# Kernel optimization log

Measured on AMD Instinct MI355X. Metric: run time of the kernel, lower is better.

## Reference

```python
import jax, jax.numpy as jnp
from jax import lax
import numpy as np

D_MODEL = 1024
BATCH = 16
SEQ = 256
DEPTH = 1
DEC_BATCH = 2
DEC_SEQ = 1024

GRID_W = 64
D_MIX = D_MODEL
D_A = D_MIX // 2
D_B = D_MIX - D_A
H_A = 4
H_B = 4
DV_A = D_A // H_A
DK_A = DV_A // 2
DV_B = D_B // H_B
DK_B = DV_B // 2
R_ALPHA = 16
TAU_GLA = 16.0
CONV_K = 3
CHUNK = 64
D_FF = 4 * D_MODEL
EPS = 1e-6
SPLIT_SIZES = (H_A * DK_A, H_A * DK_A, D_A, D_A, 2 * R_ALPHA,
               H_B * DK_B, H_B * DK_B, D_B, D_B, 4 * H_B)
D_IN = sum(SPLIT_SIZES)


def rmsnorm(x, w):
    x32 = x.astype(jnp.float32)
    y = x32 * lax.rsqrt(jnp.mean(x32 * x32, axis=-1, keepdims=True) + EPS)
    return (y * w.astype(jnp.float32)).astype(x.dtype)


def head_rmsnorm(o, w):
    y = o * lax.rsqrt(jnp.mean(o * o, axis=-1, keepdims=True) + EPS)
    B, T, H, dv = o.shape
    return y.reshape(B, T, H * dv) * w.astype(jnp.float32)


def rev(a):
    return jnp.flip(a, axis=1)


def to_chunks(a):
    B, T, H = a.shape[:3]
    N = T // CHUNK
    if a.ndim == 4:
        return a.reshape(B, N, CHUNK, H, a.shape[-1]).transpose(1, 0, 3, 2, 4)
    return a.reshape(B, N, CHUNK, H).transpose(1, 0, 3, 2)


def from_chunks(o):
    N, B, H, L, d = o.shape
    return o.transpose(1, 0, 3, 2, 4).reshape(B, N * L, H, d)


def grid_dwconv(u, w, rows):
    B, T, C = u.shape
    img = u.reshape(B, rows, T // rows, C)
    out = lax.conv_general_dilated(img, w[:, :, None, :].astype(u.dtype), window_strides=(1, 1), padding='SAME',
                                   dimension_numbers=('NHWC', 'HWIO', 'NHWC'), feature_group_count=C)
    return out.reshape(B, T, C)


def gla_scan(q, k, v, g, S0):
    mask = jnp.tril(jnp.ones((CHUNK, CHUNK), dtype=bool))

    def step(S, inp):
        qc, kc, vc, gc = inp
        b = jnp.cumsum(gc, axis=2)
        diff = jnp.where(mask[:, :, None], b[:, :, :, None, :] - b[:, :, None, :, :], -jnp.inf)
        scores = jnp.einsum('bhtd,bhsd,bhtsd->bhts', qc, kc, jnp.exp(diff))
        o = jnp.einsum('bhts,bhsv->bhtv', scores, vc) + jnp.einsum('bhtd,bhdv->bhtv', qc * jnp.exp(b), S)
        bL = b[:, :, -1]
        S = jnp.exp(bL)[..., None] * S + jnp.einsum('bhsd,bhsv->bhdv', kc * jnp.exp(bL[:, :, None] - b), vc)
        return S, o

    S, o = lax.scan(step, S0.astype(jnp.float32), (to_chunks(q), to_chunks(k), to_chunks(v), to_chunks(g)))
    return from_chunks(o), S


def mlstm_scan(q, k, v, ig, lf, C0, n0, m0):
    mask = jnp.tril(jnp.ones((CHUNK, CHUNK), dtype=bool))

    def step(carry, inp):
        C, n, m = carry
        qc, kc, vc, ic, fc = inp
        F = jnp.cumsum(fc, axis=-1)
        D = jnp.where(mask, F[..., :, None] - F[..., None, :] + ic[..., None, :], -jnp.inf)
        inter = F + m[..., None]
        mt = jnp.maximum(inter, jnp.max(D, axis=-1))
        w_inter = jnp.exp(inter - mt)
        s = jnp.einsum('bhtd,bhsd->bhts', qc, kc) * jnp.exp(D - mt[..., None])
        num = jnp.einsum('bhts,bhsv->bhtv', s, vc) + w_inter[..., None] * jnp.einsum('bhtd,bhdv->bhtv', qc, C)
        den = jnp.sum(s, axis=-1) + w_inter * jnp.einsum('bhtd,bhd->bht', qc, n)
        h = num / jnp.maximum(jnp.abs(den), jnp.exp(-mt))[..., None]
        FL = F[..., -1]
        m_new = mt[..., -1]
        a = jnp.exp(FL + m - m_new)
        wk = jnp.exp(FL[..., None] - F + ic - m_new[..., None])
        C = a[..., None, None] * C + jnp.einsum('bhs,bhsd,bhsv->bhdv', wk, kc, vc)
        n = a[..., None] * n + jnp.einsum('bhs,bhsd->bhd', wk, kc)
        return (C, n, m_new), h

    f32 = jnp.float32
    (C, n, m), h = lax.scan(step, (C0.astype(f32), n0.astype(f32), m0.astype(f32)),
                            (to_chunks(q), to_chunks(k), to_chunks(v), to_chunks(ig), to_chunks(lf)))
    return from_chunks(h), C, n, m


def mixer(h, rows, S_gla, C_m, n_m, m_m, w_in, w_alpha2, b_alpha, b_mgate, conv_w, gnorm_a_w, gnorm_b_w, w_out):
    f32 = jnp.float32
    B, T, _ = h.shape
    z = h @ w_in
    qa, ka, va, ga, ra, qb, kb, vb, ob, gb = jnp.split(z, np.cumsum(SPLIT_SIZES)[:-1].tolist(), axis=-1)
    qa = qa.astype(f32).reshape(B, T, H_A, DK_A) * (DK_A ** -0.5)
    ka = ka.astype(f32).reshape(B, T, H_A, DK_A)
    va = va.astype(f32).reshape(B, T, H_A, DV_A)
    ra = ra.astype(f32).reshape(B, T, 2, R_ALPHA)
    loga = jax.nn.log_sigmoid(jnp.einsum('btzr,zrk->btzk', ra, w_alpha2.astype(f32)) + b_alpha.astype(f32)) / TAU_GLA
    loga = loga.reshape(B, T, 2, H_A, DK_A)
    oa_f, Sa_f = gla_scan(qa, ka, va, loga[:, :, 0], S_gla[:, 0])
    oa_b, Sa_b = gla_scan(rev(qa), rev(ka), rev(va), rev(loga[:, :, 1]), S_gla[:, 1])
    out_a = head_rmsnorm(oa_f + rev(oa_b), gnorm_a_w) * jax.nn.silu(ga.astype(f32))
    qk = jax.nn.silu(grid_dwconv(jnp.concatenate([qb, kb], axis=-1), conv_w, rows)).astype(f32)
    qb, kb = jnp.split(qk, 2, axis=-1)
    qb = qb.reshape(B, T, H_B, DK_B) * (DK_B ** -0.5)
    kb = kb.reshape(B, T, H_B, DK_B)
    vb = vb.astype(f32).reshape(B, T, H_B, DV_B)
    gates = gb.astype(f32).reshape(B, T, 4, H_B) + b_mgate.astype(f32)
    hb_f, C_f, n_f, m_f = mlstm_scan(qb, kb, vb, gates[:, :, 0], jax.nn.log_sigmoid(gates[:, :, 1]),
                                     C_m[:, 0], n_m[:, 0], m_m[:, 0])
    hb_b, C_b, n_b, m_b = mlstm_scan(rev(qb), rev(kb), rev(vb), rev(gates[:, :, 2]),
                                     rev(jax.nn.log_sigmoid(gates[:, :, 3])), C_m[:, 1], n_m[:, 1], m_m[:, 1])
    out_b = head_rmsnorm(hb_f + rev(hb_b), gnorm_b_w) * jax.nn.sigmoid(ob.astype(f32))
    out = jnp.concatenate([out_a, out_b], axis=-1).astype(h.dtype) @ w_out
    new_states = (jnp.stack([Sa_f, Sa_b], axis=1), jnp.stack([C_f, C_b], axis=1),
                  jnp.stack([n_f, n_b], axis=1), jnp.stack([m_f, m_b], axis=1))
    return out, new_states


def block(x, cond, rows, states, w_ada, b_ada, norm1_w, norm2_w, mix_params, w_ff1, w_ff2):
    mod = (jax.nn.silu(cond) @ w_ada + b_ada)[:, None, :]
    sh1, sc1, g1, sh2, sc2, g2 = jnp.split(mod.astype(x.dtype), 6, axis=-1)
    h = rmsnorm(x, norm1_w) * (1 + sc1) + sh1
    y, new_states = mixer(h, rows, *states, *mix_params)
    x = x + g1 * y
    h = rmsnorm(x, norm2_w) * (1 + sc2) + sh2
    x = x + g2 * (jnp.square(jax.nn.relu(h @ w_ff1)) @ w_ff2)
    return x, new_states


def setup_inputs(seed: int = 0) -> dict:
    key = jax.random.key(seed)
    ks = jax.random.split(key, 24)
    f32 = jnp.float32

    def nrm(k, shape, scale):
        return jax.random.normal(k, shape, f32) * scale

    gate_offset = jnp.array([0.0, 3.0, 0.0, 3.0], f32)[None, :, None]
    return {
        "x_prompt": nrm(ks[0], (BATCH, SEQ, D_MODEL), 1.0),
        "x_sample": nrm(ks[1], (DEC_BATCH, DEC_SEQ, D_MODEL), 1.0),
        "c": nrm(ks[2], (DEC_BATCH, D_MODEL), 1.0),
        "state_gla": nrm(ks[3], (DEC_BATCH, DEPTH, 2, H_A, DK_A, DV_A), 0.5),
        "state_mlstm_C": nrm(ks[4], (DEC_BATCH, DEPTH, 2, H_B, DK_B, DV_B), 0.5),
        "state_mlstm_n": jnp.abs(nrm(ks[5], (DEC_BATCH, DEPTH, 2, H_B, DK_B), 0.5)),
        "state_mlstm_m": nrm(ks[6], (DEC_BATCH, DEPTH, 2, H_B), 0.5),
        "c_ctx": nrm(ks[7], (D_MODEL,), 1.0),
        "w_ada": nrm(ks[8], (DEPTH, D_MODEL, 6 * D_MODEL), 0.5 * D_MODEL ** -0.5),
        "b_ada": nrm(ks[9], (DEPTH, 6 * D_MODEL), 0.02),
        "norm1_w": 1.0 + nrm(ks[10], (DEPTH, D_MODEL), 0.02),
        "norm2_w": 1.0 + nrm(ks[11], (DEPTH, D_MODEL), 0.02),
        "w_in": nrm(ks[12], (DEPTH, D_MODEL, D_IN), D_MODEL ** -0.5),
        "w_alpha2": nrm(ks[13], (DEPTH, 2, R_ALPHA, H_A * DK_A), R_ALPHA ** -0.5),
        "b_alpha": nrm(ks[14], (DEPTH, 2, H_A * DK_A), 0.1),
        "b_mgate": gate_offset + nrm(ks[15], (DEPTH, 4, H_B), 0.1),
        "conv_w": nrm(ks[16], (DEPTH, CONV_K, CONV_K, 2 * H_B * DK_B), 1.0 / CONV_K),
        "gnorm_a_w": 1.0 + nrm(ks[17], (DEPTH, D_A), 0.02),
        "gnorm_b_w": 1.0 + nrm(ks[18], (DEPTH, D_B), 0.02),
        "w_out": nrm(ks[19], (DEPTH, D_MIX, D_MODEL), D_MIX ** -0.5),
        "w_ff1": nrm(ks[20], (DEPTH, D_MODEL, D_FF), D_MODEL ** -0.5),
        "w_ff2": nrm(ks[21], (DEPTH, D_FF, D_MODEL), D_FF ** -0.5),
        "final_norm_w": 1.0 + nrm(ks[22], (D_MODEL,), 0.02),
    }


def reference(x_prompt, x_sample, c, state_gla, state_mlstm_C, state_mlstm_n, state_mlstm_m, c_ctx,
              w_ada, b_ada, norm1_w, norm2_w, w_in, w_alpha2, b_alpha, b_mgate, conv_w,
              gnorm_a_w, gnorm_b_w, w_out, w_ff1, w_ff2, final_norm_w):
    f32 = jnp.float32
    Bp = x_prompt.shape[0]
    rows_lat = x_sample.shape[1] // GRID_W
    zero_states = (jnp.zeros((Bp, 2, H_A, DK_A, DV_A), f32), jnp.zeros((Bp, 2, H_B, DK_B, DV_B), f32),
                   jnp.zeros((Bp, 2, H_B, DK_B), f32), jnp.zeros((Bp, 2, H_B), f32))
    xp = x_prompt
    xs = x_sample
    s_gla, s_C, s_n, s_m = [], [], [], []
    for l in range(DEPTH):
        mix_params = (w_in[l], w_alpha2[l], b_alpha[l], b_mgate[l], conv_w[l], gnorm_a_w[l], gnorm_b_w[l], w_out[l])
        xp, ctx_states = block(xp, c_ctx[None, :], 1, zero_states, w_ada[l], b_ada[l], norm1_w[l], norm2_w[l],
                               mix_params, w_ff1[l], w_ff2[l])
        s_gla.append(ctx_states[0]); s_C.append(ctx_states[1]); s_n.append(ctx_states[2]); s_m.append(ctx_states[3])
        cached = (state_gla[:, l], state_mlstm_C[:, l], state_mlstm_n[:, l], state_mlstm_m[:, l])
        xs, _ = block(xs, c, rows_lat, cached, w_ada[l], b_ada[l], norm1_w[l], norm2_w[l],
                      mix_params, w_ff1[l], w_ff2[l])
    y_prompt = rmsnorm(xp, final_norm_w)
    y_sample = rmsnorm(xs, final_norm_w)
    dt = x_prompt.dtype
    new_state_gla = jnp.stack(s_gla, axis=1).astype(dt)
    new_state_mlstm_C = jnp.stack(s_C, axis=1).astype(dt)
    new_state_mlstm_n = jnp.stack(s_n, axis=1).astype(dt)
    new_state_mlstm_m = jnp.stack(s_m, axis=1).astype(dt)
    return (y_prompt, y_sample, new_state_gla, new_state_mlstm_C, new_state_mlstm_n, new_state_mlstm_m)
```

## Files before the change

kernel.hip:

```cpp
#include <hip/hip_runtime.h>
#include <hip/hip_cooperative_groups.h>
#include <cstdio>
#include <cstdint>
namespace cg = cooperative_groups;

#define LAS __attribute__((address_space(3)))
typedef unsigned short bf16_t;
typedef short bf16x8 __attribute__((ext_vector_type(8)));
typedef float f32x4 __attribute__((ext_vector_type(4)));
typedef unsigned u32x4 __attribute__((ext_vector_type(4)));
typedef unsigned u32x2 __attribute__((ext_vector_type(2)));

constexpr int DM = 1024, NTOK = 6144, NPR = 4096, DIN = 3120, LDZ = 3328, DFF = 4096;
constexpr int QA = 0, KA = 256, VA = 512, GA = 1024, RA = 1536, QB = 1568, KB = 1824, VB = 2080, OB = 2592, GB = 3104;
constexpr int NWAVES = 8, NTHR = 512;
constexpr float EPS = 1e-6f;

constexpr size_t WS_MOD = 0;
constexpr size_t WS_BAR = 73728;
constexpr size_t WS_ZERO_BYTES = 73728 + 5504 * 4;
constexpr size_t WS_WIN = 131072;
constexpr size_t WS_WOUT = WS_WIN + (size_t)LDZ * DM * 2;
constexpr size_t WS_W1 = WS_WOUT + (size_t)DM * DM * 2;
constexpr size_t WS_W2 = WS_W1 + (size_t)DFF * DM * 2;
constexpr size_t WS_XN = WS_W2 + (size_t)DFF * DM * 2;
constexpr size_t WS_Z = WS_XN + (size_t)NTOK * DM * 2;
constexpr size_t WS_MIX = WS_Z + (size_t)NTOK * LDZ * 2;
constexpr size_t WS_X1 = WS_MIX + (size_t)NTOK * DM * 2;
constexpr size_t WS_X2B = WS_X1 + (size_t)NTOK * DM * 4;
constexpr size_t WS_U = WS_X2B + (size_t)NTOK * DM * 4;
constexpr size_t WS_VEC = WS_U + (size_t)NTOK * DFF * 2;
constexpr size_t WS_STW = WS_VEC + (size_t)1536 * 256 * 4;
constexpr size_t WS_QK = WS_STW + (size_t)1536 * 8192 * 2;
constexpr size_t WS_END = WS_QK + (size_t)1536 * 8192 * 2;

#ifndef DUP
#define DUP 0
#endif
constexpr int LDS_BYTES = 132 * 1024;

struct Args {
    const float* x_prompt; const float* x_sample; const float* c; const float* st_gla; const float* st_C; const float* st_n; const float* st_m; const float* c_ctx;
    const float* w_ada; const float* b_ada; const float* norm1_w; const float* norm2_w; const float* w_in; const float* w_alpha2; const float* b_alpha; const float* b_mgate;
    const float* conv_w; const float* gnorm_a_w; const float* gnorm_b_w; const float* w_out; const float* w_ff1; const float* w_ff2; const float* final_norm_w;
    float* out; unsigned char* ws;
};

__device__ __forceinline__ int fresh_tid() { int t = threadIdx.x; asm volatile("" : "+v"(t)); return t; }
__device__ __forceinline__ float bflo(unsigned w) { return __uint_as_float(w << 16); }
__device__ __forceinline__ float bfhi(unsigned w) { return __uint_as_float(w & 0xffff0000u); }
typedef __bf16 bf16x2v_ __attribute__((ext_vector_type(2)));
typedef float f32x2v_ __attribute__((ext_vector_type(2)));
__device__ __forceinline__ unsigned cvt_pk_bf16(float lo, float hi) { const f32x2v_ f = {lo, hi}; const bf16x2v_ b = __builtin_convertvector(f, bf16x2v_); return __builtin_bit_cast(unsigned, b); }
__device__ __forceinline__ bf16_t f2bf1(float x) { return (bf16_t)(cvt_pk_bf16(x, x) & 0xffffu); }
__device__ __forceinline__ float logsig(float x) { return fminf(x, 0.f) - __logf(1.f + __expf(-fabsf(x))); }
__device__ __forceinline__ float sigmoidf_(float x) { return 1.f / (1.f + __expf(-x)); }
__device__ __forceinline__ float siluf_(float x) { return x / (1.f + __expf(-x)); }
__device__ __forceinline__ float wave_sum(float v) {
#pragma unroll
    for (int o = 1; o < 64; o <<= 1) v += __shfl_xor(v, o);
    return v;
}
__device__ __forceinline__ float scan_sum(float v, int lane, int rev) {
#pragma unroll
    for (int o = 1; o < 64; o <<= 1) {
        const float t = rev ? __shfl_down(v, o) : __shfl_up(v, o);
        const bool ok = rev ? (lane + o < 64) : (lane >= o);
        v += ok ? t : 0.f;
    }
    return v;
}
__device__ __forceinline__ float scan_max(float v, int lane, int rev) {
#pragma unroll
    for (int o = 1; o < 64; o <<= 1) {
        const float t = rev ? __shfl_down(v, o) : __shfl_up(v, o);
        const bool ok = rev ? (lane + o < 64) : (lane >= o);
        v = ok ? fmaxf(v, t) : v;
    }
    return v;
}
__device__ __forceinline__ void unpack8(const u32x4 a, float (&f)[8]) {
    f[0] = bflo(a.x); f[1] = bfhi(a.x); f[2] = bflo(a.y); f[3] = bfhi(a.y); f[4] = bflo(a.z); f[5] = bfhi(a.z); f[6] = bflo(a.w); f[7] = bfhi(a.w);
}
__device__ __forceinline__ u32x4 pack8(const float (&f)[8]) {
    u32x4 o; o.x = cvt_pk_bf16(f[0], f[1]); o.y = cvt_pk_bf16(f[2], f[3]); o.z = cvt_pk_bf16(f[4], f[5]); o.w = cvt_pk_bf16(f[6], f[7]); return o;
}

// ... 34 lines not shown
}
__device__ __forceinline__ void xcd_barrier(const XcdBarrier& b) {
    asm volatile("s_waitcnt vmcnt(0)" ::: "memory");
    __syncthreads();
    if (threadIdx.x == 0) {
        unsigned* bar = b.bar;
        __builtin_amdgcn_s_waitcnt(0);
        unsigned nloc = b.st[0], nx = b.st[1];
        if (nloc == 0u) { xcd_barrier_complete(bar, b.x, nloc, nx); b.st[0] = nloc; b.st[1] = nx; }
        const unsigned old = xb_add(&bar[XB_XSUB(b.x)], 1u);
        const unsigned gen = old / nloc;
        if (old + 1u == (gen + 1u) * nloc) {
            __builtin_amdgcn_fence(__ATOMIC_RELEASE, "agent");
            asm volatile("s_waitcnt vmcnt(0)" ::: "memory");
            const unsigned og = xb_add(&bar[XB_TOP], 1u);
            const unsigned tg = og / nx;
            if (og + 1u == (tg + 1u) * nx) xb_add(&bar[XB_TOPGEN], 1u);
            else XB_SPIN(xb_ld(&bar[XB_TOPGEN]) == tg, bar);
            __builtin_amdgcn_fence(__ATOMIC_ACQUIRE, "agent");
            xb_add(&bar[XB_XGEN(b.x)], 1u);
            asm volatile("s_waitcnt vmcnt(0)" ::: "memory");
        } else {
            XB_SPIN(xb_ld(&bar[XB_XGEN(b.x)]) == gen, bar);
            __builtin_amdgcn_fence(__ATOMIC_ACQUIRE, "agent");
            asm volatile("s_waitcnt vmcnt(0)" ::: "memory");
        }
    }
    __syncthreads();
}

__device__ __forceinline__ void xcd_local_barrier(const XcdBarrier& b) {
    asm volatile("s_waitcnt vmcnt(0)" ::: "memory");
    __syncthreads();
    if (threadIdx.x == 0) {
        unsigned* bar = b.bar;
        __builtin_amdgcn_s_waitcnt(0);
        const unsigned nloc = b.st[0];
        const unsigned old = xb_add(&bar[XB_LSUB(b.x)], 1u);
        const unsigned gen = old / nloc;
        if (old + 1u == (gen + 1u) * nloc) xb_add(&bar[XB_LGEN(b.x)], 1u);
        else XB_SPIN(xb_ld(&bar[XB_LGEN(b.x)]) == gen, bar);
        __builtin_amdgcn_fence(__ATOMIC_ACQUIRE, "agent");
        asm volatile("s_waitcnt vmcnt(0)" ::: "memory");
    }
    __syncthreads();
}

namespace pg8 {
constexpr int BM = 256, BK = 64, HALF = 128, HTB = HALF * BK * 2, STAGE_BYTES = 8 * HTB, NXCD = 8, WGM = 8;
__host__ __device__ __forceinline__ int lds_byte(int r, int c) { const int st = (r >> 4) * 2 + (c >> 5), rr = r & 15, cc = c & 31, ob = rr * 64 + cc * 2; return st * 1024 + (ob ^ (((ob >> 9) & 1) << 5)); }
__host__ __device__ __forceinline__ void stage_rc(int b, int& R, int& C) { const int st = b / 1024, sb = b % 1024, swz = sb ^ (((sb >> 9) & 1) << 5); R = (st >> 1) * 16 + swz / 64; C = (st & 1) * 32 + (swz % 64) / 2; }
__host__ __device__ __forceinline__ int perm32(int rho) { const int n = rho >> 4, i = rho & 15; return 8 * (i >> 2) + 4 * n + (i & 3); }

struct Unit { int pm, pn, ks; };
struct Gemm { const bf16_t* A; const bf16_t* Bt; int lda, ldb, K; };

struct Order {
    int nM, nN, nmn, ntot, G, c, aff, ks_;
    __device__ void init(int M, int N, int KS, int G_, int c_) { nM = M / BM; nN = N / BM; nmn = nM * nN; ntot = nmn * KS; G = G_; c = c_; ks_ = KS; aff = (G_ == 256 && nM == 24) ? 1 : 0; }
    __device__ bool next(int i, Unit& u) const {
        int pm, pn, ks;
        if (aff) {
            const int x = c & 7, li = c >> 3, per = nN * ks_, e = li + 32 * i;
            if (e >= 3 * per) return false;
            const int r = e / 3, q = e - 3 * r;
            pm = 3 * x + q; pn = r / ks_; ks = r - pn * ks_;
        } else {
            const int L = i * G + c; if (L >= ntot) return false;
            ks = L / nmn; int wgid = L - ks * nmn;
            { const int q = nmn / NXCD, r = nmn % NXCD, xcd = wgid % NXCD, off = wgid / NXCD; wgid = (xcd < r ? xcd * (q + 1) : r * (q + 1) + (xcd - r) * q) + off; }
            const int nig = WGM * nN, gid = wgid / nig, fm = gid * WGM, gsz = (nM - fm) < WGM ? (nM - fm) : WGM;
            pm = fm + ((wgid % nig) % gsz); pn = (wgid % nig) / gsz;
        }
        u.pm = pm; u.pn = pn; u.ks = ks; return true;
    }
};

template <int ACT  > struct EpiBf16 {
    static constexpr bool PERM = true;
    bf16_t* O; int ldc;
    __device__ __forceinline__ void operator()(const f32x4 (&acc)[2][2][4][2], const Unit& u, int wr, int wc, int fr, int fq) const {
        const int row0 = u.pm * BM + wr * 64 + fr, col0 = u.pn * BM + wc * 32 + 8 * fq;
#pragma unroll
        for (int ai = 0; ai < 2; ++ai)
#pragma unroll
            for (int m = 0; m < 4; ++m) { bf16_t* rowp = O + (size_t)(row0 + ai * HALF + m * 16) * ldc + col0;
#pragma unroll
                for (int bj = 0; bj < 2; ++bj) { f32x4 v0 = acc[ai][bj][m][0], v1 = acc[ai][bj][m][1];
                    if (ACT == 1) {
#pragma unroll
                        for (int j = 0; j < 4; ++j) { const float a = fmaxf(v0[j], 0.f), b = fmaxf(v1[j], 0.f); v0[j] = a * a; v1[j] = b * b; } }
                    u32x4 w; w.x = cvt_pk_bf16(v0[0], v0[1]); w.y = cvt_pk_bf16(v0[2], v0[3]); w.z = cvt_pk_bf16(v1[0], v1[1]); w.w = cvt_pk_bf16(v1[2], v1[3]);
                    *(u32x4*)(rowp + bj * HALF) = w; } }
    }
};
struct EpiRes {
    static constexpr bool PERM = false;
    const float* xp; const float* xs;
    float* o0; float* o1;
    const float* mod; const float* bada; int goff; int mode;
    __device__ __forceinline__ void operator()(const f32x4 (&acc)[2][2][4][2], const Unit& u, int wr, int wc, int fr, int fq) const {
        const int row0 = u.pm * BM + wr * 64 + fr, col0 = u.pn * BM + wc * 32 + 4 * fq;
        const int cond = u.pm < 16 ? 0 : 1 + ((u.pm - 16) >> 2);
        f32x4 gv[2][2];
#pragma unroll
        for (int bj = 0; bj < 2; ++bj)
#pragma unroll
            for (int n = 0; n < 2; ++n) gv[bj][n] = *(const f32x4*)(mod + cond * 6144 + goff + col0 + bj * HALF + n * 16) + *(const f32x4*)(bada + goff + col0 + bj * HALF + n * 16);
        float* outb = (u.ks == 0) ? o0 : o1;
#pragma unroll
        for (int ai = 0; ai < 2; ++ai)
#pragma unroll
            for (int m = 0; m < 4; ++m) { const int r = row0 + ai * HALF + m * 16;
                const float* bp = nullptr;
                if (mode == 0) bp = (r < NPR ? xp + (size_t)r * DM : xs + (size_t)(r - NPR) * DM) + col0;
                else if (u.ks == 0) bp = o0 + (size_t)r * DM + col0;
                float* op = outb + (size_t)r * DM + col0;
#pragma unroll
                for (int bj = 0; bj < 2; ++bj)
#pragma unroll
                    for (int n = 0; n < 2; ++n) { f32x4 v = gv[bj][n] * acc[ai][bj][m][n]; if (bp) v += *(const f32x4*)(bp + bj * HALF + n * 16); *(f32x4*)(op + bj * HALF + n * 16) = v; } }
    }
};

template <class Epi>
__device__ __forceinline__ void gemm_phase(LAS unsigned char* lds, const Gemm g, const Order& S, const Epi& E) {
    const int tid = fresh_tid(), wid = __builtin_amdgcn_readfirstlane(tid >> 6), lane = tid & 63, wr = wid >> 2, wc = wid & 3, fr = lane & 15, fq = lane >> 4;
    const int nt = g.K / BK;
    unsigned voffA[2], voffB[2];
#pragma unroll
    for (int i = 0; i < 2; ++i) { int R, C; stage_rc(tid * 16 + i * 8192, R, C); const int Rb = Epi::PERM ? ((R & ~31) + perm32(R & 31)) : R;
        voffA[i] = (unsigned)(R * g.lda + C) * 2u; voffB[i] = (unsigned)(Rb * g.ldb + C) * 2u; }
    const size_t kstep = (size_t)(BK * 2);
    const size_t hstepA = (size_t)HALF * g.lda * 2, hstepB = (size_t)HALF * g.ldb * 2;
    const size_t tstepA = 2 * hstepA, tstepB = 2 * hstepB;
    const unsigned ldsw = (unsigned)wid * 1024u;
    const int aoff = lds_byte(wr * 64 + fr, fq * 8), boff = lds_byte(wc * 32 + fr, fq * 8);
#define PG8_SA(b, h) (((b) * 2 + (h)) * HTB)
#define PG8_SB(b, h) ((4 + (b) * 2 + (h)) * HTB)
// ... 116 lines not shown

__device__ __forceinline__ void stage_vT(const bf16_t* zr, int vcol0, LAS bf16_t* VT, int w, int l) {
    const u32x4* vp = (const u32x4*)(zr + vcol0 + 16 * w);
    const u32x4 a = vp[0], b = vp[1];
    LAS bf16_t* vt = VT + (16 * w) * LROW + l;
    vt[0 * LROW] = (bf16_t)(a.x & 0xffffu); vt[1 * LROW] = (bf16_t)(a.x >> 16); vt[2 * LROW] = (bf16_t)(a.y & 0xffffu); vt[3 * LROW] = (bf16_t)(a.y >> 16);
    vt[4 * LROW] = (bf16_t)(a.z & 0xffffu); vt[5 * LROW] = (bf16_t)(a.z >> 16); vt[6 * LROW] = (bf16_t)(a.w & 0xffffu); vt[7 * LROW] = (bf16_t)(a.w >> 16);
    vt[8 * LROW] = (bf16_t)(b.x & 0xffffu); vt[9 * LROW] = (bf16_t)(b.x >> 16); vt[10 * LROW] = (bf16_t)(b.y & 0xffffu); vt[11 * LROW] = (bf16_t)(b.y >> 16);
    vt[12 * LROW] = (bf16_t)(b.z & 0xffffu); vt[13 * LROW] = (bf16_t)(b.z >> 16); vt[14 * LROW] = (bf16_t)(b.w & 0xffffu); vt[15 * LROW] = (bf16_t)(b.w >> 16);
}

__device__ __forceinline__ void stage_weights(const Args& P, LAS unsigned char* lds, int type, int h, int tid) {
    LAS float* WA = (LAS float*)(lds + L_WA);
    if (type == 0) {
        for (int i = tid; i < 2 * 17 * 64; i += NTHR) { const int dir = i / (17 * 64), r = (i / 64) % 17, d = i & 63;
            WA[i] = (r < 16) ? P.w_alpha2[(dir * 16 + r) * 256 + h * 64 + d] : P.b_alpha[dir * 256 + h * 64 + d]; }
    } else {
        for (int i = tid; i < 9 * 128; i += NTHR) { const int tap = i >> 7, c = i & 127;
            WA[i] = P.conv_w[tap * 512 + (c < 64 ? h * 64 + c : 256 + h * 64 + (c - 64))]; }
    }
}
__device__ __forceinline__ void gla_gate(LAS unsigned char* lds, const bf16_t* zr, int dir, int w, int l, float (&b)[8], float (&bL)[8]) {
    const LAS float* WA = (const LAS float*)(lds + L_WA) + dir * 17 * 64 + 8 * w;
    const u32x4* rp = (const u32x4*)(zr + RA + dir * 16);
    float ra[16];
    { float t0[8], t1[8]; unpack8(rp[0], t0); unpack8(rp[1], t1);
#pragma unroll
      for (int i = 0; i < 8; ++i) { ra[i] = t0[i]; ra[8 + i] = t1[i]; } }
    float x[8];
    { const f32x4 c0 = *(const LAS f32x4*)(WA + 16 * 64), c1 = *(const LAS f32x4*)(WA + 16 * 64 + 4);
      x[0] = c0.x; x[1] = c0.y; x[2] = c0.z; x[3] = c0.w; x[4] = c1.x; x[5] = c1.y; x[6] = c1.z; x[7] = c1.w; }
#pragma unroll
    for (int r = 0; r < 16; ++r) { if ((r & 3) == 0) __builtin_amdgcn_sched_barrier(0);
        const f32x4 w0 = *(const LAS f32x4*)(WA + r * 64), w1 = *(const LAS f32x4*)(WA + r * 64 + 4);
        x[0] += ra[r] * w0.x; x[1] += ra[r] * w0.y; x[2] += ra[r] * w0.z; x[3] += ra[r] * w0.w; x[4] += ra[r] * w1.x; x[5] += ra[r] * w1.y; x[6] += ra[r] * w1.z; x[7] += ra[r] * w1.w; }
#pragma unroll
    for (int dd = 0; dd < 8; ++dd) {
        const float g = logsig(x[dd]) * (1.f / 16.f);
        b[dd] = scan_sum(g, l, dir);
        bL[dd] = __shfl(b[dd], dir ? 0 : 63);
    }
}

__device__ __forceinline__ void ml_gate(const Args& P, const bf16_t* zr, int dir, int h, int l, float& F, float& u, float& mloc) {
    const float ig = bflo((unsigned)zr[GB + (2 * dir) * 4 + h]) + P.b_mgate[(2 * dir) * 4 + h];
    const float fg = bflo((unsigned)zr[GB + (2 * dir + 1) * 4 + h]) + P.b_mgate[(2 * dir + 1) * 4 + h];
    const float lf = logsig(fg);
    F = scan_sum(lf, l, dir);
    u = ig - F;
    mloc = F + scan_max(u, l, dir);
}

template <bool WANT_Q>
__device__ __forceinline__ void ml_conv(LAS unsigned char* lds, const bf16_t* Z, int cgi, int n, bool sample, int h, int w, int l, float (&qv)[8], float (&kv)[8]) {
    const LAS float* WA = (const LAS float*)(lds + L_WA);
    float aq[8], ak[8];
#pragma unroll
    for (int i = 0; i < 8; ++i) { aq[i] = 0.f; ak[i] = 0.f; }
    const int chq = h * 64 + 8 * w;
#pragma unroll
    for (int dr = -1; dr <= 1; ++dr) {
        if (!sample && dr != 0) continue;
        const bool rok = sample ? (n + dr >= 0 && n + dr < 16) : true;
#pragma unroll
        for (int dc = -1; dc <= 1; ++dc) {
            const int col = l + dc;
            const bool cok = sample ? (col >= 0 && col < 64) : (64 * n + col >= 0 && 64 * n + col < 256);
            const bool ok = rok && cok;
            const long rr = (long)64 * (cgi + dr) + col;
            u32x4 zq = (u32x4){0u, 0u, 0u, 0u}, zk = (u32x4){0u, 0u, 0u, 0u};
            if (ok) { const bf16_t* zp = Z + (size_t)rr * LDZ; if (WANT_Q) zq = *(const u32x4*)(zp + QB + chq); zk = *(const u32x4*)(zp + KB + chq); }
            __builtin_amdgcn_sched_barrier(0);
            const LAS float* tp = WA + ((dr + 1) * 3 + (dc + 1)) * 128 + 8 * w;
            float fq[8], fk[8]; unpack8(zq, fq); unpack8(zk, fk);
            const f32x4 k0 = *(const LAS f32x4*)(tp + 64), k1 = *(const LAS f32x4*)(tp + 68);
            ak[0] += fk[0] * k0.x; ak[1] += fk[1] * k0.y; ak[2] += fk[2] * k0.z; ak[3] += fk[3] * k0.w; ak[4] += fk[4] * k1.x; ak[5] += fk[5] * k1.y; ak[6] += fk[6] * k1.z; ak[7] += fk[7] * k1.w;
            if (WANT_Q) { const f32x4 q0 = *(const LAS f32x4*)(tp), q1 = *(const LAS f32x4*)(tp + 4);
                aq[0] += fq[0] * q0.x; aq[1] += fq[1] * q0.y; aq[2] += fq[2] * q0.z; aq[3] += fq[3] * q0.w; aq[4] += fq[4] * q1.x; aq[5] += fq[5] * q1.y; aq[6] += fq[6] * q1.z; aq[7] += fq[7] * q1.w; }
        }
    }
#pragma unroll
    for (int i = 0; i < 8; ++i) { qv[i] = WANT_Q ? siluf_(aq[i]) * 0.125f : 0.f; kv[i] = siluf_(ak[i]); }
}

template <int type>
__device__ __forceinline__ void scan1_item(const Args& P, LAS unsigned char* lds, int cgi, int h) {
    const int tid = fresh_tid(), w = __builtin_amdgcn_readfirstlane(tid >> 6), l = tid & 63;
    const bf16_t* Z = (const bf16_t*)(P.ws + WS_Z);
    bf16_t* DS = (bf16_t*)(P.ws + WS_U); float* VEC = (float*)(P.ws + WS_VEC);
    LAS bf16_t* KT = (LAS bf16_t*)(lds + L_KT); LAS bf16_t* VT = (LAS bf16_t*)(lds + L_VT);
    const bf16_t* zr = Z + (size_t)(64 * cgi + l) * LDZ;
    const bool sample = cgi >= 64; const int n = sample ? (cgi & 15) : (cgi & 3);
    const int dt = w & 3, vh = w >> 2, lr = l & 15, lq = l >> 4;
    __syncthreads();
    float kf[8], qf[8];
    bf16_t* QK = (bf16_t*)(P.ws + WS_QK);
    if (type == 0) {
        stage_vT(zr, VA + h * 128, VT, w, l);
        unpack8(*(const u32x4*)(zr + KA + h * 64 + 8 * w), kf);
        unpack8(*(const u32x4*)(zr + QA + h * 64 + 8 * w), qf);
    } else {
        stage_vT(zr, VB + h * 128, VT, w, l);
        for (int i = tid; i < 16 * 64; i += NTHR) VT[(128 + (i >> 6)) * LROW + (i & 63)] = (i < 64) ? (bf16_t)0x3F80u : (bf16_t)0u;
        ml_conv<true>(lds, Z, cgi, n, sample, h, w, l, qf, kf);
        bf16_t* qk0 = QK + (size_t)(((96 + cgi) * 4 + h) * 2) * 8192;
        *(u32x4*)(qk0 + l * 64 + 8 * w) = pack8(qf);
        *(u32x4*)(qk0 + 4096 + l * 64 + 8 * w) = pack8(kf);
    }
    for (int dir = 0; dir < 2; ++dir) {
        const int slot = ((type * 96 + cgi) * 4 + h) * 2 + dir;
        if (type == 0) {
            float b[8], bL[8]; gla_gate(lds, zr, dir, w, l, b, bL);
#pragma unroll
            for (int dd = 0; dd < 8; ++dd) KT[(8 * w + dd) * LROW + l] = f2bf1(kf[dd] * __expf(bL[dd] - b[dd]));
            if (l == 0) {
#pragma unroll
                for (int dd = 0; dd < 8; ++dd) VEC[slot * 256 + 8 * w + dd] = __expf(bL[dd]);
            }
            float qt[8], kt[8];
#pragma unroll
            for (int dd = 0; dd < 8; ++dd) { qt[dd] = qf[dd] * __expf(b[dd]) * 0.125f; kt[dd] = kf[dd] * __expf(-b[dd]); }
            *(u32x4*)(QK + (size_t)slot * 8192 + l * 64 + 8 * w) = pack8(qt);
            *(u32x4*)(QK + (size_t)slot * 8192 + 4096 + l * 64 + 8 * w) = pack8(kt);
        } else {
            float F, u, mloc; ml_gate(P, zr, dir, h, l, F, u, mloc);
            const float FL = __shfl(F, dir ? 0 : 63), mlL = __shfl(mloc, dir ? 0 : 63);
            const float wk = __expf(FL + u - mlL);
#pragma unroll
            for (int dd = 0; dd < 8; ++dd) KT[(8 * w + dd) * LROW + l] = f2bf1(kf[dd] * wk);
            if (w == 0 && l == 0) { VEC[slot * 256 + 64] = FL; VEC[slot * 256 + 65] = mlL; }
            if (w == 0) { float* gv = (float*)(QK + (size_t)(((96 + cgi) * 4 + h) * 2 + 1) * 8192) + dir * 192; gv[l] = F; gv[64 + l] = u; gv[128 + l] = mloc; }
        }
        __syncthreads();
        const bf16x8 kb0 = frag(KT, 16 * dt + lr, lq * 8), kb1 = frag(KT, 16 * dt + lr, lq * 8 + 32);
        bf16_t* dsp = DS + (size_t)slot * 8192 + (16 * dt + lr) * 128 + lq * 4;
#pragma unroll
        for (int i = 0; i < 4; ++i) { const int vt = 4 * vh + i;
            f32x4 acc = (f32x4){0.f, 0.f, 0.f, 0.f};
            acc = mma(frag(VT, 16 * vt + lr, lq * 8), kb0, acc); acc = mma(frag(VT, 16 * vt + lr, lq * 8 + 32), kb1, acc);
            u32x2 o2; o2.x = cvt_pk_bf16(acc[0], acc[1]); o2.y = cvt_pk_bf16(acc[2], acc[3]); *(u32x2*)(dsp + 16 * vt) = o2; }
        if (type == 1 && vh == 1) {
            f32x4 acc = (f32x4){0.f, 0.f, 0.f, 0.f};
            acc = mma(frag(VT, 128 + lr, lq * 8), kb0, acc); acc = mma(frag(VT, 128 + lr, lq * 8 + 32), kb1, acc);
            if (lq == 0) VEC[slot * 256 + 16 * dt + lr] = acc[0];
        }
        __syncthreads();
    }
}


template <int NB>
__device__ __forceinline__ void prefix_unit(const Args& P, int unit) {
    const int tid = fresh_tid();
    int type, seq, h, dir, half;
    if (unit < 64) { half = unit & 1; const int c = unit >> 1; dir = c & 1; h = (c >> 1) & 3; seq = 16 + ((c >> 3) & 1); type = c >> 4; }
    else { const int u2 = unit - 64; half = u2 & 1; const int c = u2 >> 1; dir = c & 1; h = (c >> 1) & 3; seq = (c >> 3) & 15; type = c >> 7; }
    const bool sample = seq >= 16; const int NCH = sample ? 16 : 4; const int cgi0 = sample ? 64 + (seq - 16) * 16 : seq * 4; const int bs = sample ? seq - 16 : seq;
    const int v = tid & 127, dg = (tid >> 7) + 4 * half;
    const size_t sbase = (size_t)((bs * 2 + dir) * 4 + h);
    const bf16_t* DS = (const bf16_t*)(P.ws + WS_U); float* VEC = (float*)(P.ws + WS_VEC); bf16_t* STW = (bf16_t*)(P.ws + WS_STW);
    const bool nthr = (half == 0) && (tid < 64);
    float S[8]; float nst = 0.f, m_prev = 0.f;
    if (sample) {
        const float* s0 = (type == 0 ? P.st_gla : P.st_C) + sbase * 8192;
#pragma unroll
        for (int dd = 0; dd < 8; ++dd) S[dd] = s0[(8 * dg + dd) * 128 + v];
        if (type == 1) { nst = nthr ? P.st_n[sbase * 64 + tid] : 0.f; m_prev = P.st_m[sbase]; }
    } else {
#pragma unroll
        for (int dd = 0; dd < 8; ++dd) S[dd] = 0.f;
    }
    const int slot0 = ((type * 96 + cgi0) * 4 + h) * 2 + dir;
    for (int jb = 0; jb < NCH; jb += NB) {
        float D[NB][8], DEC[NB][8], SC[NB][3];
#pragma unroll
        for (int uu = 0; uu < NB; ++uu) {
            const int j = dir ? NCH - 1 - (jb + uu) : jb + uu; const int slot = slot0 + 8 * j;
            const bf16_t* dsj = DS + (size_t)slot * 8192; const float* vj = VEC + slot * 256;
#pragma unroll
            for (int dd = 0; dd < 8; ++dd) D[uu][dd] = bflo((unsigned)dsj[(8 * dg + dd) * 128 + v]);
            if (type == 0) { const f32x4 e0 = *(const f32x4*)(vj + 8 * dg), e1 = *(const f32x4*)(vj + 8 * dg + 4);
                DEC[uu][0] = e0.x; DEC[uu][1] = e0.y; DEC[uu][2] = e0.z; DEC[uu][3] = e0.w; DEC[uu][4] = e1.x; DEC[uu][5] = e1.y; DEC[uu][6] = e1.z; DEC[uu][7] = e1.w; }
            else { SC[uu][0] = vj[64]; SC[uu][1] = vj[65]; SC[uu][2] = nthr ? vj[tid] : 0.f; }
        }
#pragma unroll
        for (int uu = 0; uu < NB; ++uu) {
            const int j = dir ? NCH - 1 - (jb + uu) : jb + uu; const int slot = slot0 + 8 * j;
            *(u32x4*)(STW + (size_t)slot * 8192 + v * 64 + 8 * dg) = pack8(S);
            float a = 1.f, bsc = 1.f;
            if (type == 1) {
                if (nthr) VEC[slot * 256 + 128 + tid] = nst;
                if (half == 0 && tid == 0) VEC[slot * 256 + 66] = m_prev;
                const float FLj = SC[uu][0], mlj = SC[uu][1]; const float m_new = fmaxf(FLj + m_prev, mlj);
                a = __expf(FLj + m_prev - m_new); bsc = __expf(mlj - m_new); m_prev = m_new;
                nst = a * nst + bsc * SC[uu][2];
            }
#pragma unroll
            for (int dd = 0; dd < 8; ++dd) S[dd] = ((type == 0) ? DEC[uu][dd] : a) * S[dd] + bsc * D[uu][dd];
        }
    }
    if (!sample) {
        float* og = P.out + (size_t)NTOK * DM + (type == 0 ? 0 : 1048576) + sbase * 8192;
#pragma unroll
        for (int dd = 0; dd < 8; ++dd) og[(8 * dg + dd) * 128 + v] = S[dd];
        if (type == 1) {
            if (nthr) P.out[(size_t)NTOK * DM + 2097152 + sbase * 64 + tid] = nst;
            if (half == 0 && tid == 0) P.out[(size_t)NTOK * DM + 2097152 + 8192 + sbase] = m_prev;
        }
    }
}

template <int type> struct S2A { u32x4 va, vb, q, k; };
template <int type> struct S2D { u32x4 q, k; float F, u, mloc, m_prev; const float* np; bf16x8 sf[4][2]; };

template <int type>
__device__ __forceinline__ void s2_loadA(const Args& P, int cgi, int h, int w, int l, int tt, int vh, int lr, int lq, S2A<type>& a) {
    const bf16_t* Z = (const bf16_t*)(P.ws + WS_Z);
    const bf16_t* zr = Z + (size_t)(64 * cgi + l) * LDZ;
    const u32x4* vp = (const u32x4*)(zr + (type == 0 ? VA : VB) + h * 128 + 16 * w);
    a.va = vp[0]; a.vb = vp[1];
    if (type == 1) { const bf16_t* qk0 = (const bf16_t*)(P.ws + WS_QK) + (size_t)(((96 + cgi) * 4 + h) * 2) * 8192;
        a.q = *(const u32x4*)(qk0 + l * 64 + 8 * w); a.k = *(const u32x4*)(qk0 + 4096 + l * 64 + 8 * w); }
}
template <int type>
__device__ __forceinline__ void s2_loadD(const Args& P, int cgi, int h, int dir, int w, int l, int vh, int lr, int lq, S2D<type>& d) {
    const int slot = ((type * 96 + cgi) * 4 + h) * 2 + dir;
    const bf16_t* stg = (const bf16_t*)(P.ws + WS_STW) + (size_t)slot * 8192;
#pragma unroll
    for (int i = 0; i < 4; ++i) { d.sf[i][0] = *(const bf16x8*)(stg + (16 * (4 * vh + i) + lr) * 64 + lq * 8); d.sf[i][1] = *(const bf16x8*)(stg + (16 * (4 * vh + i) + lr) * 64 + lq * 8 + 32); }
    const bf16_t* QK = (const bf16_t*)(P.ws + WS_QK);
    if (type == 0) { d.q = *(const u32x4*)(QK + (size_t)slot * 8192 + l * 64 + 8 * w); d.k = *(const u32x4*)(QK + (size_t)slot * 8192 + 4096 + l * 64 + 8 * w); }
    else {
        const float* VEC = (const float*)(P.ws + WS_VEC);
        const float* gv = (const float*)(QK + (size_t)(((96 + cgi) * 4 + h) * 2 + 1) * 8192) + dir * 192;
        d.F = gv[l]; d.u = gv[64 + l]; d.mloc = gv[128 + l]; d.m_prev = VEC[slot * 256 + 66];
        d.np = VEC + slot * 256 + 128 + lq * 8;
    }
}
template <int type>
// ... 147 lines not shown
    bf16_t* WIN = (bf16_t*)(ws + WS_WIN); bf16_t* WOUT = (bf16_t*)(ws + WS_WOUT); bf16_t* W1 = (bf16_t*)(ws + WS_W1); bf16_t* W2 = (bf16_t*)(ws + WS_W2);
    bf16_t* XN = (bf16_t*)(ws + WS_XN); bf16_t* Z = (bf16_t*)(ws + WS_Z); bf16_t* MIX = (bf16_t*)(ws + WS_MIX);
    float* X1 = (float*)(ws + WS_X1); float* X2B = (float*)(ws + WS_X2B); bf16_t* U = (bf16_t*)(ws + WS_U);
    volatile LAS unsigned* bst = (volatile LAS unsigned*)(lds + 131072);
    if (tid < 2) bst[tid] = 0u;
    __syncthreads();
    const XcdBarrier bar = xcd_barrier_post((unsigned*)(ws + WS_BAR), bst);

    {
        LAS float* scr = (LAS float*)(lds + wave * 8448);
        LAS float* sc = (LAS float*)(lds + 8 * 8448);
        for (int i = tid; i < 3 * DM; i += NTHR) { const int c = i >> 10, k = i & 1023; const float v = (c == 0) ? P.c_ctx[k] : P.c[(c - 1) * DM + k]; sc[i] = v / (1.f + __expf(-v)); }
        __syncthreads();
        for (int it = gw; it < 1536; it += NGW) {
            const int cb = it >> 4, kc = it & 15, col = cb * 64 + lane;
            const float* wp = P.w_ada + (size_t)(kc * 64) * 6144 + col;
            float a0 = 0.f, a1 = 0.f, a2 = 0.f;
#pragma unroll 16
            for (int k = 0; k < 64; ++k) { const float wv = __builtin_nontemporal_load(wp + (size_t)k * 6144); a0 += sc[kc * 64 + k] * wv; a1 += sc[DM + kc * 64 + k] * wv; a2 += sc[2 * DM + kc * 64 + k] * wv; }
            unsafeAtomicAdd(MOD + col, a0); unsafeAtomicAdd(MOD + 6144 + col, a1); unsafeAtomicAdd(MOD + 2 * 6144 + col, a2);
        }
        constexpr int I_IN = (DM / 64) * (LDZ / 32), I_O = (DM / 64) * (DM / 32), I_1 = (DM / 64) * (DFF / 32), I_2 = (DFF / 64) * (DM / 32);
        const bool ff_later = (G > 96 + 32);
        for (int it = gw; it < I_IN + I_O + (ff_later ? 0 : I_1 + I_2); it += NGW) {
            int r = it;
            if (r < I_IN) { transpose_item(P.w_in, DM, DIN, LDZ, WIN, scr, r, lane); continue; } r -= I_IN;
            if (r < I_O) { transpose_item(P.w_out, DM, DM, DM, WOUT, scr, r, lane); continue; } r -= I_O;
            if (r < I_1) { transpose_item(P.w_ff1, DM, DFF, DFF, W1, scr, r, lane); continue; } r -= I_1;
            transpose_item(P.w_ff2, DFF, DM, DM, W2, scr, r, lane);
        }
    }
    xcd_barrier(bar);
    if (tid == 0) { unsigned okc = 1u; for (int j = 0; j < 8; ++j) okc &= (xb_ld((unsigned*)(ws + WS_BAR) + XB_XCNT(j)) == 32u) ? 1u : 0u; bst[4] = (G == 256) ? okc : 0u; }
    __syncthreads();
    const bool aff = (G == 256);
    const bool realx = __builtin_amdgcn_readfirstlane((int)bst[4]) != 0;
    const int ax = realx ? __builtin_amdgcn_readfirstlane((int)bst[3]) : (bx & 7), ali = realx ? __builtin_amdgcn_readfirstlane((int)bst[2]) : (bx >> 3);
    const bool lseam = aff && realx;
#define SEAM_LOCAL() do { if (lseam) xcd_local_barrier(bar); else xcd_barrier(bar); } while (0)
    const int vbx = aff ? (ax + 8 * ali) : bx;
    const int rm0 = aff ? 768 * ax + ali * NWAVES + wave : gw, rmstep = aff ? 256 : NGW, rmend = aff ? 768 * ax + 768 : NTOK;
    for (int rep_p1 = 0; rep_p1 < ((DUP & 2) ? 2 : 1); ++rep_p1) {
    if (DUP & 512) { for (int q = 0; q < 8; ++q) xcd_barrier(bar); }
    { const int lane = fresh_tid() & 63;
    for (int m = rm0; m < rmend; m += rmstep) {
        const float* xr = m < NPR ? P.x_prompt + (size_t)m * DM : P.x_sample + (size_t)(m - NPR) * DM;
        const int cond = m < NPR ? 0 : 1 + ((m - NPR) >> 10);
        norm_mod_row(xr, P.norm1_w, MOD + cond * 6144, P.b_ada, 0, 1024, XN + (size_t)m * DM, lane);
    } }
    SEAM_LOCAL();
    }
    for (int rep_p2 = 0; rep_p2 < ((DUP & 4) ? 2 : 1); ++rep_p2) {
    {
        pg8::Gemm g{XN, WIN, DM, DM, DM}; pg8::Order S; S.init(NTOK, LDZ, 1, G, vbx);
        pg8::EpiBf16<0> E{Z, LDZ};
        pg8::gemm_phase(lds, g, S, E);
        constexpr int NU1 = (NTOK / 256) * (LDZ / 256);
        const int nbusy = NU1 - G;
        if (false && rep_p2 == 0 && nbusy >= 0 && nbusy < G && bx >= nbusy) {
            __syncthreads();
            LAS float* scr = (LAS float*)(lds + wave * 8448);
            constexpr int I_O = (DM / 64) * (DM / 32), I_1 = (DM / 64) * (DFF / 32), I_2 = (DFF / 64) * (DM / 32);
            const int lane2 = fresh_tid() & 63;
            for (int it = (bx - nbusy) * NWAVES + wave; it < I_O + I_1 + I_2; it += (G - nbusy) * NWAVES) {
                int r = it;
                if (r < I_O) { transpose_item(P.w_out, DM, DM, DM, WOUT, scr, r, lane2); continue; } r -= I_O;
                if (r < I_1) { transpose_item(P.w_ff1, DM, DFF, DFF, W1, scr, r, lane2); continue; } r -= I_1;
                transpose_item(P.w_ff2, DFF, DM, DM, W2, scr, r, lane2);
            }
        }
    }
    xcd_barrier(bar);
    }
    for (int rep_p3 = 0; rep_p3 < ((DUP & 8) ? 2 : 1); ++rep_p3) {
    {
        const int type = aff ? ((ali >> 2) & 1) : ((bx >> 2) & 1), h = aff ? (ali & 3) : (bx & 3);
        const int cq = aff ? 12 * ax + (ali >> 3) : (bx >> 3), cstep = aff ? 4 : (G >> 3), cend = aff ? 12 * ax + 12 : 96;
        __syncthreads();
        stage_weights(P, lds, type, h, fresh_tid());
        __syncthreads();
        if ((G & 7) == 0) { for (int cgi = cq; cgi < cend; cgi += cstep) { if (type == 0) scan1_item<0>(P, lds, cgi, h); else scan1_item<1>(P, lds, cgi, h); } }
    }
    xcd_barrier(bar);
    }
    for (int rep_p4 = 0; rep_p4 < ((DUP & 16) ? 2 : 1); ++rep_p4) {
    if (aff) {
        if (ax < 5) { for (int j = 0; j < 3; ++j) { const int k = ali * 3 + j, seq = 3 * ax + (k >> 5), r = k & 31; prefix_unit<4>(P, 64 + ((r & 15) | (seq << 4) | ((r >> 4) << 8))); } }
        else { const int idx = (ax - 5) * 32 + ali; if (idx < 32) prefix_unit<4>(P, 64 + ((idx & 15) | (15 << 4) | ((idx >> 4) << 8))); else prefix_unit<8>(P, idx - 32); }
    }
    else if (bx < 64 && G > 64) prefix_unit<8>(P, bx);
    else if (G > 64) { for (int u = 64 + (bx - 64); u < 576; u += G - 64) prefix_unit<4>(P, u); }
    else { for (int u = bx; u < 576; u += G) prefix_unit<4>(P, u); }
    xcd_barrier(bar);
    {
        const int type = aff ? ((ali >> 2) & 1) : ((bx >> 2) & 1), h = aff ? (ali & 3) : (bx & 3);
        const int cq = aff ? 12 * ax + (ali >> 3) : (bx >> 3), cstep = aff ? 4 : (G >> 3), cend = aff ? 12 * ax + 12 : 96;
        if ((G & 7) == 0) { if (type == 0) scan2_loop<0>(P, lds, h, cq, cstep, cend); else scan2_loop<1>(P, lds, h, cq, cstep, cend); }
    }
    SEAM_LOCAL();
    }
    for (int rep_p5 = 0; rep_p5 < ((DUP & 32) ? 2 : 1); ++rep_p5) {
    {
        pg8::Gemm g{MIX, WOUT, DM, DM, DM}; pg8::Order S; S.init(NTOK, DM, 1, G, vbx);
        pg8::EpiRes E{P.x_prompt, P.x_sample, X1, X1, MOD, P.b_ada, 2048, 0};
        pg8::gemm_phase(lds, g, S, E);
        const bool p5_idle = aff ? (ali >= 12) : (bx >= 96);
        const int p5_idx = aff ? (ali - 12) + 20 * ax : (bx - 96);
        if (G > 96 + 32 && p5_idle) {
            LAS float* scr = (LAS float*)(lds + wave * 8448);
            constexpr int I_1 = (DM / 64) * (DFF / 32), I_2 = (DFF / 64) * (DM / 32);
            const int lane2 = fresh_tid() & 63;
            for (int it = p5_idx * NWAVES + wave; it < I_1 + I_2; it += (G - 96) * NWAVES) {
                if (it < I_1) transpose_item(P.w_ff1, DM, DFF, DFF, W1, scr, it, lane2);
                else transpose_item(P.w_ff2, DFF, DM, DM, W2, scr, it - I_1, lane2);
            }
        }
    }
    SEAM_LOCAL();
    }
    for (int rep_p6 = 0; rep_p6 < ((DUP & 64) ? 2 : 1); ++rep_p6) {
    { const int lane = fresh_tid() & 63;
    for (int m = rm0; m < rmend; m += rmstep) {
        const int cond = m < NPR ? 0 : 1 + ((m - NPR) >> 10);
        norm_mod_row(X1 + (size_t)m * DM, P.norm2_w, MOD + cond * 6144, P.b_ada, 3072, 4096, XN + (size_t)m * DM, lane);
    } }
    xcd_barrier(bar);
    }
    for (int rep_p7 = 0; rep_p7 < ((DUP & 128) ? 2 : 1); ++rep_p7) {
    {
        pg8::Gemm g{XN, W1, DM, DM, DM}; pg8::Order S; S.init(NTOK, DFF, 1, G, vbx);
        pg8::EpiBf16<1> E{U, DFF};
        pg8::gemm_phase(lds, g, S, E);
    }
    SEAM_LOCAL();
    }
    {
        pg8::Gemm g{U, W2, DFF, DFF, DFF / 2}; pg8::Order S; S.init(NTOK, DM, 2, G, vbx);
        pg8::EpiRes E{nullptr, nullptr, X1, X2B, MOD, P.b_ada, 5120, 1};
        pg8::gemm_phase(lds, g, S, E);
    }
    SEAM_LOCAL();
    { const int lane = fresh_tid() & 63;
    for (int m = rm0; m < rmend; m += rmstep) {
        const f32x4* xa = (const f32x4*)(X1 + (size_t)m * DM) + lane; const f32x4* xb = (const f32x4*)(X2B + (size_t)m * DM) + lane;
        f32x4 v[4]; float s = 0.f;
// ... 33 lines not shown
```

Measured before the change: 369.0 us.

## Replace global barrier after in-projection GEMM with local seam barrier plus halo recompute

```diff
diff --git a/kernel.hip b/kernel.hip
--- a/kernel.hip
+++ b/kernel.hip
@@ -32,7 +32,8 @@
 constexpr size_t WS_VEC = WS_U + (size_t)NTOK * DFF * 2;
 constexpr size_t WS_STW = WS_VEC + (size_t)1536 * 256 * 4;
 constexpr size_t WS_QK = WS_STW + (size_t)1536 * 8192 * 2;
-constexpr size_t WS_END = WS_QK + (size_t)1536 * 8192 * 2;
+constexpr size_t WS_ZS = WS_QK + (size_t)1536 * 8192 * 2;
+constexpr size_t WS_END = WS_ZS + (size_t)4 * 256 * 768 * 2;
 
 #ifndef DUP
 #define DUP 0
@@ -173,19 +174,25 @@
 __host__ __device__ __forceinline__ void stage_rc(int b, int& R, int& C) { const int st = b / 1024, sb = b % 1024, swz = sb ^ (((sb >> 9) & 1) << 5); R = (st >> 1) * 16 + swz / 64; C = (st & 1) * 32 + (swz % 64) / 2; }
 __host__ __device__ __forceinline__ int perm32(int rho) { const int n = rho >> 4, i = rho & 15; return 8 * (i >> 2) + 4 * n + (i & 3); }
 
-struct Unit { int pm, pn, ks; };
+struct Unit { int pm, pn, ks, sh; };
 struct Gemm { const bf16_t* A; const bf16_t* Bt; int lda, ldb, K; };
 
 struct Order {
-    int nM, nN, nmn, ntot, G, c, aff, ks_;
+    int nM, nN, nmn, ntot, G, c, aff, ks_, halo = 0;
     __device__ void init(int M, int N, int KS, int G_, int c_) { nM = M / BM; nN = N / BM; nmn = nM * nN; ntot = nmn * KS; G = G_; c = c_; ks_ = KS; aff = (G_ == 256 && nM == 24) ? 1 : 0; }
     __device__ bool next(int i, Unit& u) const {
-        int pm, pn, ks;
+        int pm, pn, ks, sh = 0;
         if (aff) {
             const int x = c & 7, li = c >> 3, per = nN * ks_, e = li + 32 * i;
-            if (e >= 3 * per) return false;
-            const int r = e / 3, q = e - 3 * r;
-            pm = 3 * x + q; pn = r / ks_; ks = r - pn * ks_;
+            if (e < 3 * per) { const int r = e / 3, q = e - 3 * r;
+                pm = 3 * x + q; pn = r / ks_; ks = r - pn * ks_; }
+            else {
+                if (!halo) return false;
+                const int k = e - 3 * per, npan = (x == 6) ? 2 : ((x == 5 || x == 7) ? 1 : 0);
+                if (k >= 3 * npan) return false;
+                const int which = k / 3; pn = 6 + (k - 3 * which); ks = 0; sh = 1;
+                pm = (x == 5) ? 18 : (x == 7) ? 20 : (which == 0 ? 17 : 21);
+            }
         } else {
             const int L = i * G + c; if (L >= ntot) return false;
             ks = L / nmn; int wgid = L - ks * nmn;
@@ -193,19 +200,21 @@
             const int nig = WGM * nN, gid = wgid / nig, fm = gid * WGM, gsz = (nM - fm) < WGM ? (nM - fm) : WGM;
             pm = fm + ((wgid % nig) % gsz); pn = (wgid % nig) / gsz;
         }
-        u.pm = pm; u.pn = pn; u.ks = ks; return true;
+        u.pm = pm; u.pn = pn; u.ks = ks; u.sh = sh; return true;
     }
 };
 
 template <int ACT  > struct EpiBf16 {
     static constexpr bool PERM = true;
-    bf16_t* O; int ldc;
+    bf16_t* O; int ldc; bf16_t* ZS = nullptr;
     __device__ __forceinline__ void operator()(const f32x4 (&acc)[2][2][4][2], const Unit& u, int wr, int wc, int fr, int fq) const {
         const int row0 = u.pm * BM + wr * 64 + fr, col0 = u.pn * BM + wc * 32 + 8 * fq;
 #pragma unroll
         for (int ai = 0; ai < 2; ++ai)
 #pragma unroll
             for (int m = 0; m < 4; ++m) { bf16_t* rowp = O + (size_t)(row0 + ai * HALF + m * 16) * ldc + col0;
+                if (u.sh) { const int sp = (u.pm == 17) ? 0 : (u.pm == 18) ? 1 : (u.pm == 20) ? 2 : 3;
+                    rowp = ZS + ((size_t)sp * 256 + (row0 - u.pm * BM) + ai * HALF + m * 16) * 768 + (col0 - 1536); }
 #pragma unroll
                 for (int bj = 0; bj < 2; ++bj) { f32x4 v0 = acc[ai][bj][m][0], v1 = acc[ai][bj][m][1];
                     if (ACT == 1) {
@@ -428,7 +437,7 @@
 }
 
 template <bool WANT_Q>
-__device__ __forceinline__ void ml_conv(LAS unsigned char* lds, const bf16_t* Z, int cgi, int n, bool sample, int h, int w, int l, float (&qv)[8], float (&kv)[8]) {
+__device__ __forceinline__ void ml_conv(LAS unsigned char* lds, const bf16_t* Z, const bf16_t* ZS, int hx, int cgi, int n, bool sample, int h, int w, int l, float (&qv)[8], float (&kv)[8]) {
     const LAS float* WA = (const LAS float*)(lds + L_WA);
     float aq[8], ak[8];
 #pragma unroll
@@ -445,7 +454,11 @@
             const bool ok = rok && cok;
             const long rr = (long)64 * (cgi + dr) + col;
             u32x4 zq = (u32x4){0u, 0u, 0u, 0u}, zk = (u32x4){0u, 0u, 0u, 0u};
-            if (ok) { const bf16_t* zp = Z + (size_t)rr * LDZ; if (WANT_Q) zq = *(const u32x4*)(zp + QB + chq); zk = *(const u32x4*)(zp + KB + chq); }
+            if (ok) { const bf16_t* zp = Z + (size_t)rr * LDZ + QB;
+                if (dr != 0 && hx >= 0 && (cgi + dr) / 12 != hx) {
+                    const int pr = (cgi + dr) >> 2, sp = (pr == 17) ? 0 : (pr == 18) ? 1 : (pr == 20) ? 2 : 3;
+                    zp = ZS + ((size_t)sp * 256 + (rr & 255)) * 768 + (QB - 1536); }
+                if (WANT_Q) zq = *(const u32x4*)(zp + chq); zk = *(const u32x4*)(zp + (KB - QB) + chq); }
             __builtin_amdgcn_sched_barrier(0);
             const LAS float* tp = WA + ((dr + 1) * 3 + (dc + 1)) * 128 + 8 * w;
             float fq[8], fk[8]; unpack8(zq, fq); unpack8(zk, fk);
@@ -460,7 +473,7 @@
 }
 
 template <int type>
-__device__ __forceinline__ void scan1_item(const Args& P, LAS unsigned char* lds, int cgi, int h) {
+__device__ __forceinline__ void scan1_item(const Args& P, LAS unsigned char* lds, int cgi, int h, int hx) {
     const int tid = fresh_tid(), w = __builtin_amdgcn_readfirstlane(tid >> 6), l = tid & 63;
     const bf16_t* Z = (const bf16_t*)(P.ws + WS_Z);
     bf16_t* DS = (bf16_t*)(P.ws + WS_U); float* VEC = (float*)(P.ws + WS_VEC);
@@ -478,7 +491,7 @@
     } else {
         stage_vT(zr, VB + h * 128, VT, w, l);
         for (int i = tid; i < 16 * 64; i += NTHR) VT[(128 + (i >> 6)) * LROW + (i & 63)] = (i < 64) ? (bf16_t)0x3F80u : (bf16_t)0u;
-        ml_conv<true>(lds, Z, cgi, n, sample, h, w, l, qf, kf);
+        ml_conv<true>(lds, Z, (const bf16_t*)(P.ws + WS_ZS), hx, cgi, n, sample, h, w, l, qf, kf);
         bf16_t* qk0 = QK + (size_t)(((96 + cgi) * 4 + h) * 2) * 8192;
         *(u32x4*)(qk0 + l * 64 + 8 * w) = pack8(qf);
         *(u32x4*)(qk0 + 4096 + l * 64 + 8 * w) = pack8(kf);
@@ -525,7 +538,6 @@
 }
 
 
-template <int NB>
 __device__ __forceinline__ void prefix_unit(const Args& P, int unit) {
     const int tid = fresh_tid();
     int type, seq, h, dir, half;
@@ -547,10 +559,10 @@
         for (int dd = 0; dd < 8; ++dd) S[dd] = 0.f;
     }
     const int slot0 = ((type * 96 + cgi0) * 4 + h) * 2 + dir;
-    for (int jb = 0; jb < NCH; jb += NB) {
-        float D[NB][8], DEC[NB][8], SC[NB][3];
-#pragma unroll
-        for (int uu = 0; uu < NB; ++uu) {
+    for (int jb = 0; jb < NCH; jb += 4) {
+        float D[4][8], DEC[4][8], SC[4][3];
+#pragma unroll
+        for (int uu = 0; uu < 4; ++uu) {
             const int j = dir ? NCH - 1 - (jb + uu) : jb + uu; const int slot = slot0 + 8 * j;
             const bf16_t* dsj = DS + (size_t)slot * 8192; const float* vj = VEC + slot * 256;
 #pragma unroll
@@ -560,7 +572,7 @@
             else { SC[uu][0] = vj[64]; SC[uu][1] = vj[65]; SC[uu][2] = nthr ? vj[tid] : 0.f; }
         }
 #pragma unroll
-        for (int uu = 0; uu < NB; ++uu) {
+        for (int uu = 0; uu < 4; ++uu) {
             const int j = dir ? NCH - 1 - (jb + uu) : jb + uu; const int slot = slot0 + 8 * j;
             *(u32x4*)(STW + (size_t)slot * 8192 + v * 64 + 8 * dg) = pack8(S);
             float a = 1.f, bsc = 1.f;
@@ -814,8 +826,8 @@
     }
     for (int rep_p2 = 0; rep_p2 < ((DUP & 4) ? 2 : 1); ++rep_p2) {
     {
-        pg8::Gemm g{XN, WIN, DM, DM, DM}; pg8::Order S; S.init(NTOK, LDZ, 1, G, vbx);
-        pg8::EpiBf16<0> E{Z, LDZ};
+        pg8::Gemm g{XN, WIN, DM, DM, DM}; pg8::Order S; S.init(NTOK, LDZ, 1, G, vbx); S.halo = lseam ? 1 : 0;
+        pg8::EpiBf16<0> E{Z, LDZ, (bf16_t*)(ws + WS_ZS)};
         pg8::gemm_phase(lds, g, S, E);
         constexpr int NU1 = (NTOK / 256) * (LDZ / 256);
         const int nbusy = NU1 - G;
@@ -832,7 +844,7 @@
             }
         }
     }
-    xcd_barrier(bar);
+    SEAM_LOCAL();
     }
     for (int rep_p3 = 0; rep_p3 < ((DUP & 8) ? 2 : 1); ++rep_p3) {
     {
@@ -841,18 +853,18 @@
         __syncthreads();
         stage_weights(P, lds, type, h, fresh_tid());
         __syncthreads();
-        if ((G & 7) == 0) { for (int cgi = cq; cgi < cend; cgi += cstep) { if (type == 0) scan1_item<0>(P, lds, cgi, h); else scan1_item<1>(P, lds, cgi, h); } }
+        if ((G & 7) == 0) { for (int cgi = cq; cgi < cend; cgi += cstep) { if (type == 0) scan1_item<0>(P, lds, cgi, h, lseam ? ax : -1); else scan1_item<1>(P, lds, cgi, h, lseam ? ax : -1); } }
     }
     xcd_barrier(bar);
     }
     for (int rep_p4 = 0; rep_p4 < ((DUP & 16) ? 2 : 1); ++rep_p4) {
     if (aff) {
-        if (ax < 5) { for (int j = 0; j < 3; ++j) { const int k = ali * 3 + j, seq = 3 * ax + (k >> 5), r = k & 31; prefix_unit<4>(P, 64 + ((r & 15) | (seq << 4) | ((r >> 4) << 8))); } }
-        else { const int idx = (ax - 5) * 32 + ali; if (idx < 32) prefix_unit<4>(P, 64 + ((idx & 15) | (15 << 4) | ((idx >> 4) << 8))); else prefix_unit<8>(P, idx - 32); }
-    }
-    else if (bx < 64 && G > 64) prefix_unit<8>(P, bx);
-    else if (G > 64) { for (int u = 64 + (bx - 64); u < 576; u += G - 64) prefix_unit<4>(P, u); }
-    else { for (int u = bx; u < 576; u += G) prefix_unit<4>(P, u); }
+        if (ax < 5) { for (int j = 0; j < 3; ++j) { const int k = ali * 3 + j, seq = 3 * ax + (k >> 5), r = k & 31; prefix_unit(P, 64 + ((r & 15) | (seq << 4) | ((r >> 4) << 8))); } }
+        else { const int idx = (ax - 5) * 32 + ali; if (idx < 32) prefix_unit(P, 64 + ((idx & 15) | (15 << 4) | ((idx >> 4) << 8))); else prefix_unit(P, idx - 32); }
+    }
+    else if (bx < 64 && G > 64) prefix_unit(P, bx);
+    else if (G > 64) { for (int u = 64 + (bx - 64); u < 576; u += G - 64) prefix_unit(P, u); }
+    else { for (int u = bx; u < 576; u += G) prefix_unit(P, u); }
     xcd_barrier(bar);
     {
         const int type = aff ? ((ali >> 2) & 1) : ((bx >> 2) & 1), h = aff ? (ali & 3) : (bx & 3);
```

After: 364.7 us (median of 2 runs). About the same (-1.1%).
